# Kernel tuning notes

Hardware: AMD Instinct MI355X
Metric: run time of the kernel (lower is better)

Reference implementation:

```python
"""One layer of a bidirectional hybrid encoder trunk with parallel head groups.

Layer (pre-RMSNorm, plain residual adds):
  x = x + 1/2 * SwiGLU_1(RMSNorm(x))                      # macaron half-step FFN
  h = RMSNorm(x); z = h @ W_in                             # one combined input projection
  z -> [q | k | v | g] (retention head group) and [p] (pooling channel groups)
  retention: rotary q/k, bidirectional multi-scale decay, chunkwise recurrent form,
             per-head RMS norm, swish(g) output gate
  pooling  : 4 channel groups, centred mean over 2/4/8/16 positions minus self,
             per-group linear map, per-channel scale
  x = x + concat(retention, pooling) @ W_out               # one output projection
  x = x + 1/2 * SwiGLU_2(RMSNorm(x))                      # macaron half-step FFN
Final RMSNorm.

Inputs: x (BATCH, SEQ, D_MODEL) float32, positions (BATCH, SEQ) int32, per-layer
weights stacked over DEPTH. Output: (BATCH, SEQ, D_MODEL).
"""
import jax, jax.numpy as jnp
from jax import lax

D_MODEL = 4096
BATCH = 1
SEQ = 16384
DEPTH = 1

MIX_DIM = D_MODEL
RET_DIM = MIX_DIM // 2
POOL_DIM = MIX_DIM - RET_DIM
RET_HEADS = 8
RET_HEAD_DIM = RET_DIM // RET_HEADS
POOL_WINDOWS = (2, 4, 8, 16)
POOL_GROUPS = len(POOL_WINDOWS)
POOL_GROUP_DIM = POOL_DIM // POOL_GROUPS
PROJ_DIM = 4 * RET_DIM + POOL_DIM
D_FF = ((8 * D_MODEL // 3 + 255) // 256) * 256
CHUNK = 128
ROPE_BASE = 10000.0
EPS = 1e-6


def _rmsnorm(x, gain):
    xf = x.astype(jnp.float32)
    y = xf * lax.rsqrt(jnp.mean(xf * xf, axis=-1, keepdims=True) + EPS)
    return (y * gain.astype(jnp.float32)).astype(x.dtype)


def _swiglu(h, w_gate, w_up, w_down):
    return (jax.nn.silu(h @ w_gate) * (h @ w_up)) @ w_down


def _rotary(t, positions):
    d = t.shape[-1]
    freqs = 1.0 / (ROPE_BASE ** (jnp.arange(0, d, 2, dtype=jnp.float32) / d))
    ang = positions.astype(jnp.float32)[..., None] * freqs
    cos = jnp.cos(ang)[:, :, None, :]
    sin = jnp.sin(ang)[:, :, None, :]
    tf = t.astype(jnp.float32)
    t1, t2 = tf[..., : d // 2], tf[..., d // 2:]
    return jnp.concatenate([t1 * cos - t2 * sin, t1 * sin + t2 * cos], axis=-1)


def _retention_one_direction(q, k, v, log_gamma, include_diag):
    '''Chunkwise retention sum_{m<=n} gamma^(n-m) (q_n . k_m) v_m.
    q, k, v: (B, H, S, D) float32; log_gamma: (H,) float32 (negative).
    include_diag=False drops the m == n term.'''
    b, h, s, d = q.shape
    n_chunks = s // CHUNK

    def to_chunks(t):
        return t.reshape(b, h, n_chunks, CHUNK, t.shape[-1]).transpose(2, 0, 1, 3, 4)

    idx = jnp.arange(CHUNK, dtype=jnp.float32)
    rel = idx[:, None] - idx[None, :]
    mask = (rel >= 0) if include_diag else (rel > 0)
    lg = log_gamma[:, None, None]
    intra_decay = jnp.where(mask[None], jnp.exp(jnp.where(mask[None], rel[None], 0.0) * lg), 0.0)
    q_decay = jnp.exp((idx + 1.0)[None, :] * log_gamma[:, None])[..., None]
    k_decay = jnp.exp((CHUNK - 1.0 - idx)[None, :] * log_gamma[:, None])[..., None]
    chunk_decay = jnp.exp(CHUNK * log_gamma)[:, None, None]

    def step(state, qkv):
        qc, kc, vc = qkv
        scores = jnp.einsum('bhid,bhjd->bhij', qc, kc) * intra_decay
        inner = jnp.einsum('bhij,bhje->bhie', scores, vc)
        cross = jnp.einsum('bhid,bhde->bhie', qc * q_decay, state)
        state = state * chunk_decay + jnp.einsum('bhjd,bhje->bhde', kc * k_decay, vc)
        return state, inner + cross

    state0 = jnp.zeros((b, h, d, v.shape[-1]), jnp.float32)
    _, out = lax.scan(step, state0, (to_chunks(q), to_chunks(k), to_chunks(v)))
    return out.transpose(1, 2, 0, 3, 4).reshape(b, h, s, v.shape[-1])


def _bidirectional_retention(q, k, v, logit_fwd, logit_bwd):
    lg_f = jax.nn.log_sigmoid(logit_fwd.astype(jnp.float32))
    lg_b = jax.nn.log_sigmoid(logit_bwd.astype(jnp.float32))
    out_f = _retention_one_direction(q, k, v, lg_f, True)
    flip = lambda t: t[:, :, ::-1]
    out_b = flip(_retention_one_direction(flip(q), flip(k), flip(v), lg_b, False))
    return out_f + out_b


def _centred_mean_minus_self(p, window):
    b, s, c = p.shape
    cs = jnp.concatenate([jnp.zeros((b, 1, c), p.dtype), jnp.cumsum(p, axis=1)], axis=1)
    lo = window // 2
    hi = window - 1 - lo
    n = jnp.arange(s)
    start = jnp.clip(n - lo, 0, s)
    end = jnp.clip(n + hi + 1, 0, s)
    total = cs[:, end] - cs[:, start]
    count = (end - start).astype(p.dtype)
    return total / count[None, :, None] - p


def setup_inputs(seed: int = 0) -> dict:
    key = jax.random.key(seed)
    ks = jax.random.split(key, 24)
    f32 = jnp.float32

    def nrm(k, shape, fan_in):
        return jax.random.normal(k, shape, f32) * (fan_in ** -0.5)

    def gain(k, shape):
        return 1.0 + 0.02 * jax.random.normal(k, shape, f32)

    hh = jnp.arange(RET_HEADS, dtype=f32)
    gamma = 1.0 - jnp.exp2(-5.0 - hh)
    base_logit = jnp.log(gamma) - jnp.log1p(-gamma)

    x = jax.random.normal(ks[0], (BATCH, SEQ, D_MODEL), f32)
    positions = jnp.broadcast_to(jnp.arange(SEQ, dtype=jnp.int32)[None, :], (BATCH, SEQ))
    return {
        'x': x,
        'positions': positions,
        'ffn1_norm': gain(ks[1], (DEPTH, D_MODEL)),
        'ffn1_w_gate': nrm(ks[2], (DEPTH, D_MODEL, D_FF), D_MODEL),
        'ffn1_w_up': nrm(ks[3], (DEPTH, D_MODEL, D_FF), D_MODEL),
        'ffn1_w_down': nrm(ks[4], (DEPTH, D_FF, D_MODEL), D_FF),
        'mix_norm': gain(ks[5], (DEPTH, D_MODEL)),
        'w_in': nrm(ks[6], (DEPTH, D_MODEL, PROJ_DIM), D_MODEL),
        'ret_decay_fwd': base_logit[None] + 0.1 * jax.random.normal(ks[7], (DEPTH, RET_HEADS), f32),
        'ret_decay_bwd': base_logit[None] + 0.1 * jax.random.normal(ks[8], (DEPTH, RET_HEADS), f32),
        'ret_head_norm': gain(ks[9], (DEPTH, RET_DIM)),
        'pool_w': nrm(ks[10], (DEPTH, POOL_GROUPS, POOL_GROUP_DIM, POOL_GROUP_DIM), POOL_GROUP_DIM),
        'pool_scale': gain(ks[11], (DEPTH, POOL_DIM)),
        'w_out': nrm(ks[12], (DEPTH, MIX_DIM, D_MODEL), MIX_DIM),
        'ffn2_norm': gain(ks[13], (DEPTH, D_MODEL)),
        'ffn2_w_gate': nrm(ks[14], (DEPTH, D_MODEL, D_FF), D_MODEL),
        'ffn2_w_up': nrm(ks[15], (DEPTH, D_MODEL, D_FF), D_MODEL),
        'ffn2_w_down': nrm(ks[16], (DEPTH, D_FF, D_MODEL), D_FF),
        'final_norm': gain(ks[17], (D_MODEL,)),
    }


def reference(x, positions, ffn1_norm, ffn1_w_gate, ffn1_w_up, ffn1_w_down, mix_norm, w_in,
              ret_decay_fwd, ret_decay_bwd, ret_head_norm, pool_w, pool_scale, w_out,
              ffn2_norm, ffn2_w_gate, ffn2_w_up, ffn2_w_down, final_norm):
    b, s, _ = x.shape
    for layer in range(DEPTH):
        x = x + 0.5 * _swiglu(_rmsnorm(x, ffn1_norm[layer]), ffn1_w_gate[layer],
                              ffn1_w_up[layer], ffn1_w_down[layer])

        h = _rmsnorm(x, mix_norm[layer])
        z = h @ w_in[layer]
        q, k, v, g, p = jnp.split(z, [RET_DIM, 2 * RET_DIM, 3 * RET_DIM, 4 * RET_DIM], axis=-1)

        q = _rotary(q.reshape(b, s, RET_HEADS, RET_HEAD_DIM), positions)
        k = _rotary(k.reshape(b, s, RET_HEADS, RET_HEAD_DIM), positions) * (RET_HEAD_DIM ** -0.5)
        v = v.reshape(b, s, RET_HEADS, RET_HEAD_DIM).astype(jnp.float32)
        ret = _bidirectional_retention(q.transpose(0, 2, 1, 3), k.transpose(0, 2, 1, 3),
                                       v.transpose(0, 2, 1, 3),
                                       ret_decay_fwd[layer], ret_decay_bwd[layer])
        ret = ret.transpose(0, 2, 1, 3)
        ret = ret * lax.rsqrt(jnp.mean(ret * ret, axis=-1, keepdims=True) + EPS)
        ret = ret.reshape(b, s, RET_DIM) * ret_head_norm[layer].astype(jnp.float32)
        ret = (ret * jax.nn.silu(g.astype(jnp.float32))).astype(x.dtype)

        pf = p.astype(jnp.float32).reshape(b, s, POOL_GROUPS, POOL_GROUP_DIM)
        pooled = jnp.stack([_centred_mean_minus_self(pf[:, :, gi], w)
                            for gi, w in enumerate(POOL_WINDOWS)], axis=2)
        pool_out = jnp.einsum('bsgc,gcd->bsgd', pooled, pool_w[layer].astype(jnp.float32))
        pool_out = (pool_out.reshape(b, s, POOL_DIM) * pool_scale[layer].astype(jnp.float32)).astype(x.dtype)

        x = x + jnp.concatenate([ret, pool_out], axis=-1) @ w_out[layer]

        x = x + 0.5 * _swiglu(_rmsnorm(x, ffn2_norm[layer]), ffn2_w_gate[layer],
                              ffn2_w_up[layer], ffn2_w_down[layer])
    return _rmsnorm(x, final_norm)
```

## Files before the change

### kernel.hip

```cpp
#include <hip/hip_runtime.h>
#include <cstdio>
#include <cstdint>

namespace pg8 {
#define PG8_LAS __attribute__((address_space(3)))
typedef unsigned short bf16_t;
typedef short bf16x8 __attribute__((ext_vector_type(8)));
typedef float f32x4 __attribute__((ext_vector_type(4)));
typedef unsigned u32x4 __attribute__((ext_vector_type(4)));
constexpr int BM = 256, BK = 64, HALF = 128, HTB = HALF * BK * 2  , STAGE_BYTES = 8 * HTB, NXCD = 8, WGM = 8;

__host__ __device__ __forceinline__ int lds_byte(int r, int c) { const int st = (r >> 4) * 2 + (c >> 5), rr = r & 15, cc = c & 31, ob = rr * 64 + cc * 2; return st * 1024 + (ob ^ (((ob >> 9) & 1) << 5)); }
__host__ __device__ __forceinline__ void stage_rc(int b, int& R, int& C) { const int st = b / 1024, sb = b % 1024, swz = sb ^ (((sb >> 9) & 1) << 5); R = (st >> 1) * 16 + swz / 64; C = (st & 1) * 32 + (swz % 64) / 2; }
__host__ __device__ __forceinline__ int perm32(int rho) { const int n = rho >> 4, i = rho & 15; return 8 * (i >> 2) + 4 * n + (i & 3); }

struct Unit { int pm, pn, z; };
struct Gemm { const bf16_t* A; const bf16_t* Bt; int lda, ldb, K; };

struct SchedGrid {
    int nM, nN, nwg, G, c, wgm; size_t astep, bstep;
    __device__ __forceinline__ void init(int nM_, int nN_, int G_, int c_, int lda, int ldb, int wgm_ = WGM) { nM = nM_; nN = nN_; nwg = nM * nN; G = G_; c = c_; wgm = wgm_; astep = (size_t)BM * lda * 2; bstep = (size_t)BM * ldb * 2; }
    __device__ __forceinline__ bool next(int i, Unit& u) const {
        const long L = (long)i * G + c; if (L >= nwg) return false;
        int wgid = (int)L; { const int q = nwg / NXCD, r = nwg % NXCD, xcd = wgid % NXCD, off = wgid / NXCD; wgid = (xcd < r ? xcd * (q + 1) : r * (q + 1) + (xcd - r) * q) + off; }
        const int nig = wgm * nN, gid = wgid / nig, fm = gid * wgm, gsz = (nM - fm) < wgm ? (nM - fm) : wgm;
        u.pm = fm + ((wgid % nig) % gsz); u.pn = (wgid % nig) / gsz; u.z = 0; return true;
    }
    __device__ __forceinline__ size_t a_off(const Unit& u) const { return (size_t)u.pm * astep; }
    __device__ __forceinline__ size_t b_off(const Unit& u) const { return (size_t)u.pn * bstep; }
};

__device__ __forceinline__ unsigned cvt_pk_bf16(float lo, float hi) { unsigned r; asm volatile("v_cvt_pk_bf16_f32 %0, %1, %2" : "=v"(r) : "v"(lo), "v"(hi)); return r; }

template <class Epi, class Sched>
__device__ __forceinline__ void gemm_phase(PG8_LAS unsigned char* lds, const Gemm g, const Sched& S, const Epi& E) {
    const int tid = threadIdx.x, wid = __builtin_amdgcn_readfirstlane(tid >> 6), lane = tid & 63, wr = wid >> 2, wc = wid & 3, fr = lane & 15, fq = lane >> 4;
    int nt = g.K / BK; asm volatile("" : "+s"(nt));
    unsigned voffA[2], voffB[2];
#pragma unroll
    for (int i = 0; i < 2; ++i) { int R, C; stage_rc(tid * 16 + i * 8192, R, C); const int Rb = (R & ~31) + perm32(R & 31);
        voffA[i] = (unsigned)(R * g.lda + C) * 2u; voffB[i] = (unsigned)(Rb * g.ldb + C) * 2u; }
    const size_t kstep = (size_t)(BK * 2);
    const size_t hstepA = (size_t)HALF * g.lda * 2, hstepB = (size_t)HALF * g.ldb * 2;
    const unsigned ldsw = (unsigned)wid * 1024u;
    const int aoff = lds_byte(wr * 64 + fr, fq * 8), boff = lds_byte(wc * 32 + fr, fq * 8);
#define PG8_SA(b, h) (((b) * 2 + (h)) * HTB)
#define PG8_SB(b, h) ((4 + (b) * 2 + (h)) * HTB)
#define PG8_STAGE(bufoff, gbase, voff) do { _Pragma("unroll") for (int _i = 0; _i < 2; ++_i) \
        __builtin_amdgcn_global_load_lds((const unsigned*)((const char*)(gbase) + (voff)[_i]), (PG8_LAS unsigned*)(lds + (bufoff) + ldsw + _i * 8192), 16, 0, 0); } while (0)
#define PG8_LDA(dst, b, h) do { _Pragma("unroll") for (int m = 0; m < 4; ++m) _Pragma("unroll") for (int k = 0; k < 2; ++k) dst[m][k] = *(const PG8_LAS bf16x8*)(lds + PG8_SA(b, h) + aoff + m * 2048 + k * 1024); } while (0)
#define PG8_LDB(dst, b, h) do { _Pragma("unroll") for (int n = 0; n < 2; ++n) _Pragma("unroll") for (int k = 0; k < 2; ++k) dst[n][k] = *(const PG8_LAS bf16x8*)(lds + PG8_SB(b, h) + boff + n * 2048 + k * 1024); } while (0)
#define PG8_MMA(ai, bj, At, Bt) do { __builtin_amdgcn_s_setprio(1); _Pragma("unroll") for (int m = 0; m < 4; ++m) _Pragma("unroll") for (int n = 0; n < 2; ++n) _Pragma("unroll") for (int k = 0; k < 2; ++k) \
        acc[ai][bj][m][n] = __builtin_amdgcn_mfma_f32_16x16x32_bf16(Bt[n][k], At[m][k], acc[ai][bj][m][n], 0, 0, 0); __builtin_amdgcn_s_setprio(0); } while (0)
#define PG8_WAIT_V(n) asm volatile("s_waitcnt vmcnt(" #n ")" ::: "memory")
#define PG8_WAIT_L(n) asm volatile("s_waitcnt lgkmcnt(" #n ")" ::: "memory")
#define PG8_BAR __builtin_amdgcn_s_barrier()
#define PG8_SCHED __builtin_amdgcn_sched_barrier(0)
    Unit cur, nxt; int ui = 0;
    if (!S.next(0, cur)) return;
    f32x4 acc[2][2][4][2];
#pragma unroll
    for (int a = 0; a < 2; ++a)
#pragma unroll
        for (int b = 0; b < 2; ++b)
#pragma unroll
            for (int m = 0; m < 4; ++m)
#pragma unroll
                for (int n = 0; n < 2; ++n) acc[a][b][m][n] = (f32x4){0.f, 0.f, 0.f, 0.f};
    bf16x8 At[4][2], B0[2][2], B1[2][2];
    const char* cA = (const char*)g.A + S.a_off(cur); const char* cB = (const char*)g.Bt + S.b_off(cur);
    PG8_STAGE(PG8_SB(0, 0), cB, voffB); PG8_STAGE(PG8_SB(0, 1), cB + hstepB, voffB); PG8_STAGE(PG8_SA(0, 0), cA, voffA); PG8_STAGE(PG8_SA(0, 1), cA + hstepA, voffA);
    if (wr == 1) PG8_BAR;
    PG8_WAIT_V(2); PG8_BAR;
    PG8_STAGE(PG8_SB(1, 0), cB + kstep, voffB); PG8_STAGE(PG8_SA(1, 0), cA + kstep, voffA); PG8_STAGE(PG8_SB(1, 1), cB + hstepB + kstep, voffB);
    PG8_WAIT_V(6); PG8_BAR;
    for (;;) {
        const bool has_next = S.next(ui + 1, nxt);
        const char* nA = has_next ? (const char*)g.A + S.a_off(nxt) : cA; const char* nB = has_next ? (const char*)g.Bt + S.b_off(nxt) : cB;
        for (int t = 0; t < nt; t += 2) {
            const bool last = (t == nt - 2);
            const char* a1 = cA + (size_t)(t + 1) * kstep;
            const char* a2 = last ? nA : cA + (size_t)(t + 2) * kstep; const char* b2 = last ? nB : cB + (size_t)(t + 2) * kstep;
            const char* a3 = a2 + kstep; const char* b3 = b2 + kstep;
            PG8_LDB(B0, 0, 0); PG8_LDB(B1, 0, 1); PG8_SCHED; PG8_LDA(At, 0, 0); PG8_STAGE(PG8_SA(1, 1), a1 + hstepA, voffA);
            PG8_WAIT_V(8); PG8_WAIT_L(0); PG8_BAR; PG8_MMA(0, 0, At, B0); PG8_MMA(0, 1, At, B1); PG8_BAR; PG8_SCHED;
            PG8_LDA(At, 0, 1); PG8_STAGE(PG8_SB(0, 0), b2, voffB); PG8_STAGE(PG8_SB(0, 1), b2 + hstepB, voffB); PG8_STAGE(PG8_SA(0, 0), a2, voffA);
            PG8_WAIT_V(8); PG8_WAIT_L(0); PG8_BAR; PG8_MMA(1, 0, At, B0); PG8_MMA(1, 1, At, B1); PG8_BAR; PG8_SCHED;
            PG8_LDB(B0, 1, 0); PG8_LDB(B1, 1, 1); PG8_SCHED; PG8_LDA(At, 1, 0); PG8_STAGE(PG8_SA(0, 1), a2 + hstepA, voffA);
            PG8_WAIT_V(8); PG8_WAIT_L(0); PG8_BAR; PG8_MMA(0, 0, At, B0); PG8_MMA(0, 1, At, B1); PG8_BAR; PG8_SCHED;
            PG8_LDA(At, 1, 1); PG8_STAGE(PG8_SB(1, 0), b3, voffB); PG8_STAGE(PG8_SB(1, 1), b3 + hstepB, voffB); PG8_STAGE(PG8_SA(1, 0), a3, voffA);
            PG8_WAIT_V(8); PG8_WAIT_L(0); PG8_BAR; PG8_MMA(1, 0, At, B0); PG8_MMA(1, 1, At, B1); PG8_BAR; PG8_SCHED;
        }
        if (wr == 0) PG8_BAR;
        { int fr2 = fr, fq2 = fq; asm volatile("" : "+v"(fr2), "+v"(fq2));
          E(acc, cur, wr, wc, fr2, fq2); }
        if (!has_next) break;
#pragma unroll
        for (int a = 0; a < 2; ++a)
#pragma unroll
            for (int b = 0; b < 2; ++b)
#pragma unroll
                for (int m = 0; m < 4; ++m)
#pragma unroll
                    for (int n = 0; n < 2; ++n) acc[a][b][m][n] = (f32x4){0.f, 0.f, 0.f, 0.f};
        cur = nxt; cA = nA; cB = nB; ++ui;
        if (wr == 1) PG8_BAR;
    }
    PG8_WAIT_V(0);
    PG8_BAR;
#undef PG8_SA
#undef PG8_SB
#undef PG8_STAGE
#undef PG8_LDA
#undef PG8_LDB
#undef PG8_MMA
#undef PG8_WAIT_V
#undef PG8_WAIT_L
#undef PG8_BAR
#undef PG8_SCHED
}
}

constexpr int NWAVES = 8;
constexpr int S_ = 16384, DM = 4096, FF = 11008, PROJ = 10240, RD = 2048, NH = 8, HD = 256, CH = 256, NCH = S_ / CH, PD = 2048;
constexpr float EPS = 1e-6f;
constexpr int KCAT = 768;

constexpr size_t MiB = 1u << 20;
constexpr size_t WS_CTL = 0, CTL_ZERO_BYTES = 1 * MiB;
constexpr size_t WS_TAB = 1 * MiB;
constexpr size_t WS_CS = 2 * MiB;
constexpr size_t WS_WPOOL = 18 * MiB;
constexpr size_t WS_WIN = 20 * MiB, WS_WOUT = 100 * MiB, WS_WGU2 = 132 * MiB, WS_WD2 = 304 * MiB;
constexpr size_t WS_XB = 390 * MiB;
constexpr size_t WS_WGU1 = 518 * MiB, WS_WD1 = 690 * MiB, WS_ACT = 776 * MiB;
constexpr size_t WS_QROW = 518 * MiB, WS_KROW = 582 * MiB, WS_KDT = 646 * MiB  , WS_GS = 774 * MiB, WS_PB = 838 * MiB, WS_POOLED = 902 * MiB;
constexpr size_t WS_ACAT = 966 * MiB, WS_BCAT = 1158 * MiB, WS_END = 1350 * MiB;
constexpr size_t WS_MIX = 1350 * MiB, WS_END2 = 1478 * MiB;
static_assert(WS_WIN + (size_t)PROJ * DM * 2 <= WS_WOUT && WS_WOUT + (size_t)DM * DM * 2 <= WS_WGU2 && WS_WGU2 + (size_t)2 * FF * DM * 2 <= WS_WD2 && WS_WD2 + (size_t)DM * FF * 2 <= WS_XB, "weights map");
static_assert(WS_XB + (size_t)S_ * DM * 2 <= WS_WGU1 && WS_WGU1 + (size_t)2 * FF * DM * 2 <= WS_WD1 && WS_WD1 + (size_t)DM * FF * 2 <= WS_ACT && WS_ACT + (size_t)S_ * FF * 2 <= WS_END, "ffn map");
static_assert(WS_ACAT + (size_t)NH * S_ * KCAT * 2 <= WS_BCAT && WS_BCAT + (size_t)NH * NCH * HD * KCAT * 2 <= WS_END && WS_POOLED + (size_t)S_ * PD * 2 <= WS_ACAT, "mixer map");
constexpr int CW_BAR = 4096;
constexpr int CW_RSQ = 16384;

constexpr int RING_OFF = 0, RING_BYTES = 131072;
constexpr int LDS_BYTES = 147456;
constexpr int EPI_SCR_OFF = 135168;
constexpr int MISC_OFF = LDS_BYTES - 256;
constexpr int TR_LD = 65, TR_BYTES = 64 * TR_LD * 4;
static_assert(NWAVES * TR_BYTES <= EPI_SCR_OFF + 4096 && EPI_SCR_OFF + 4096 <= MISC_OFF, "LDS map");

#define GAS __attribute__((address_space(1)))
#define LAS __attribute__((address_space(3)))
typedef unsigned short bf16;
typedef unsigned v4u __attribute__((ext_vector_type(4)));
typedef unsigned v2u __attribute__((ext_vector_type(2)));
typedef float f32x4 __attribute__((ext_vector_type(4)));
typedef GAS unsigned gu32;
#define RLX_AGENT __ATOMIC_RELAXED, __HIP_MEMORY_SCOPE_AGENT
#define LDS_WAIT() asm volatile("s_waitcnt lgkmcnt(0)" ::: "memory")
#define VM_WAIT() asm volatile("s_waitcnt vmcnt(0)" ::: "memory")
__device__ __forceinline__ unsigned f2bf(float f) { unsigned u = __builtin_bit_cast(unsigned, f); return (u + 0x7fffu + ((u >> 16) & 1u)) >> 16; }
// ... 113 lines not shown
#pragma unroll
        for (int ai = 0; ai < 2; ++ai)
#pragma unroll
            for (int m = 0; m < 4; ++m) { const int row = row0 + ai * 128 + m * 16; const size_t off = (size_t)row * DM + col0; float ss = 0.f;
#pragma unroll
                for (int bj = 0; bj < 2; ++bj) { accv v0, v1; unpack8(xo[ai][m][bj], v0, v1);
                    v0 = v0 + acc[ai][bj][m][0] * scale; v1 = v1 + acc[ai][bj][m][1] * scale;
                    ss += (v0[0] * v0[0] + v0[1] * v0[1]) + (v0[2] * v0[2] + v0[3] * v0[3]) + (v1[0] * v1[0] + v1[1] * v1[1]) + (v1[2] * v1[2] + v1[3] * v1[3]);
                    *(v4u*)(xs + off + bj * 128) = pack8(v0, v1); }
                ss += __shfl_xor(ss, 16); ss += __shfl_xor(ss, 32);
                if (fq == 0) atomicAdd(rowsq + row, ss); }
    }
};

__device__ __forceinline__ float dpp_xor1(float v) { return __builtin_bit_cast(float, __builtin_amdgcn_mov_dpp(__builtin_bit_cast(int, v), 0xB1, 0xF, 0xF, true)); }
__device__ __forceinline__ void tstore2(bf16* p, float x0, float x1, bool odd) {
    const float recv = dpp_xor1(odd ? x0 : x1);
    *(unsigned*)p = pk2(odd ? recv : x0, odd ? x1 : recv);
}
struct EpiZ {
    static constexpr bool PERM = true;
    const float* rowsq; const float* cs; const float* l2tab;
    bf16 *qrow, *krow, *kdt, *gs, *pb, *acat, *bcat;
    __device__ __forceinline__ void operator()(const accv (&acc)[2][2][4][2], const Unit& u, int wr, int wc, int fr, int fq) const {
        const int type = u.pn >> 3, h = u.pn & 7, c = u.pm;
        const int i0 = wr * 64 + fr, d1 = wc * 32 + 8 * fq;
        const bool odd = (fr & 1) != 0;
        float rsv[2][4];
#pragma unroll
        for (int ai = 0; ai < 2; ++ai)
#pragma unroll
            for (int m = 0; m < 4; ++m) rsv[ai][m] = rowsq[c * 256 + i0 + ai * 128 + m * 16];
#pragma unroll
        for (int ai = 0; ai < 2; ++ai)
#pragma unroll
            for (int m = 0; m < 4; ++m) rsv[ai][m] = 1.0f / sqrtf(rsv[ai][m] * (1.0f / DM) + EPS);
        if (type <= 1) {
            float l2a = l2tab[h], l2b = l2tab[8 + h];
            accv tc[2][2], ts[2][2];
            { const size_t o = (size_t)(c * 256 + i0) * 128 + d1; tc[0][0] = *(const accv*)(cs + o); tc[0][1] = *(const accv*)(cs + o + 4); ts[0][0] = *(const accv*)(cs + (size_t)S_ * 128 + o); ts[0][1] = *(const accv*)(cs + (size_t)S_ * 128 + o + 4); }
#pragma unroll
            for (int ai = 0; ai < 2; ++ai)
#pragma unroll
                for (int m = 0; m < 4; ++m) { const int g = ai * 4 + m, cb = g & 1, i = i0 + ai * 128 + m * 16, s = c * 256 + i;
                    if (g < 7) { const int in = i0 + ((g + 1) >> 2) * 128 + ((g + 1) & 3) * 16; const size_t o = (size_t)(c * 256 + in) * 128 + d1;
                        tc[cb ^ 1][0] = *(const accv*)(cs + o); tc[cb ^ 1][1] = *(const accv*)(cs + o + 4); ts[cb ^ 1][0] = *(const accv*)(cs + (size_t)S_ * 128 + o); ts[cb ^ 1][1] = *(const accv*)(cs + (size_t)S_ * 128 + o + 4); }
                    const float rs = rsv[ai][m];
                    accv r1[2], r2[2];
                    r1[0] = acc[ai][0][m][0] * tc[cb][0] - acc[ai][1][m][0] * ts[cb][0]; r1[1] = acc[ai][0][m][1] * tc[cb][1] - acc[ai][1][m][1] * ts[cb][1];
                    r2[0] = acc[ai][0][m][0] * ts[cb][0] + acc[ai][1][m][0] * tc[cb][0]; r2[1] = acc[ai][0][m][1] * ts[cb][1] + acc[ai][1][m][1] * tc[cb][1];
                    if (type == 0) {
                        const size_t o = (size_t)s * RD + h * 256 + d1;
                        *(v4u*)(qrow + o) = pack8(r1[0] * rs, r1[1] * rs); *(v4u*)(qrow + o + 128) = pack8(r2[0] * rs, r2[1] * rs);
                        const float sf = rs * fast_exp2(l2a * (float)(i + 1)), sb = rs * fast_exp2(l2b * (float)(CH - i));
                        const size_t oa = ((size_t)h * S_ + s) * KCAT + 256 + d1;
                        *(v4u*)(acat + oa) = pack8(r1[0] * sf, r1[1] * sf); *(v4u*)(acat + oa + 128) = pack8(r2[0] * sf, r2[1] * sf);
                        *(v4u*)(acat + oa + 256) = pack8(r1[0] * sb, r1[1] * sb); *(v4u*)(acat + oa + 384) = pack8(r2[0] * sb, r2[1] * sb);
                    } else {
                        const float rk = rs * 0.0625f;
                        const size_t o = (size_t)s * RD + h * 256 + d1;
                        *(v4u*)(krow + o) = pack8(r1[0] * rk, r1[1] * rk); *(v4u*)(krow + o + 128) = pack8(r2[0] * rk, r2[1] * rk);
                        const float sf = rk * fast_exp2(l2a * (float)(CH - 1 - i)), sb = rk * fast_exp2(l2b * (float)i);
                        bf16* tf = kdt + ((size_t)h * 256 + d1 + (odd ? 1 : 0)) * S_ + s - (odd ? 1 : 0); bf16* tb = tf + (size_t)RD * S_;
#pragma unroll
                        for (int n = 0; n < 2; ++n)
#pragma unroll
                            for (int j = 0; j < 4; j += 2) { const size_t t = (size_t)(4 * n + j) * S_;
                                tstore2(tf + t, r1[n][j] * sf, r1[n][j + 1] * sf, odd); tstore2(tf + t + (size_t)128 * S_, r2[n][j] * sf, r2[n][j + 1] * sf, odd);
                                tstore2(tb + t, r1[n][j] * sb, r1[n][j + 1] * sb, odd); tstore2(tb + t + (size_t)128 * S_, r2[n][j] * sb, r2[n][j + 1] * sb, odd); }
                    }
                    asm volatile("" : "+v"(l2a), "+v"(l2b) :: "memory"); }
        } else if (type == 2) {
            bf16* base = bcat + ((size_t)(h * NCH + c) * 256 + d1 + (odd ? 1 : 0)) * KCAT - (odd ? 1 : 0);
#pragma unroll
            for (int ai = 0; ai < 2; ++ai)
#pragma unroll
                for (int m = 0; m < 4; ++m) { const int i = i0 + ai * 128 + m * 16; const float rs = rsv[ai][m];
#pragma unroll
                    for (int bj = 0; bj < 2; ++bj)
#pragma unroll
                        for (int n = 0; n < 2; ++n)
#pragma unroll
                            for (int j = 0; j < 4; j += 2) tstore2(base + (size_t)(bj * 128 + 4 * n + j) * KCAT + i, acc[ai][bj][m][n][j] * rs, acc[ai][bj][m][n][j + 1] * rs, odd); }
        } else {
            bf16* dst = (type == 3) ? gs : pb;
#pragma unroll
            for (int ai = 0; ai < 2; ++ai)
#pragma unroll
                for (int m = 0; m < 4; ++m) { const int i = i0 + ai * 128 + m * 16, s = c * 256 + i; const float rs = rsv[ai][m];
#pragma unroll
                    for (int bj = 0; bj < 2; ++bj) { accv v0 = acc[ai][bj][m][0] * rs, v1 = acc[ai][bj][m][1] * rs;
                        if (type == 3) {
#pragma unroll
                            for (int j = 0; j < 4; ++j) { v0[j] = silu_f(v0[j]); v1[j] = silu_f(v1[j]); } }
                        *(v4u*)(dst + (size_t)s * RD + h * 256 + bj * 128 + d1) = pack8(v0, v1); } }
        }
    }
};

struct EpiKV {
    static constexpr bool PERM = true;
    bf16* bcat;
    __device__ __forceinline__ void operator()(const accv (&acc)[2][2][4][2], const Unit& u, int wr, int wc, int fr, int fq) const {
        bf16* base = bcat + ((size_t)(u.pn * NCH + u.pm) * 256) * KCAT + 256 + 256 * u.z + wc * 32 + 8 * fq;
        const int r0 = wr * 64 + fr;
#pragma unroll
        for (int ai = 0; ai < 2; ++ai)
#pragma unroll
            for (int m = 0; m < 4; ++m) { bf16* rp = base + (size_t)(r0 + ai * 128 + m * 16) * KCAT;
#pragma unroll
                for (int bj = 0; bj < 2; ++bj) *(v4u*)(rp + bj * 128) = pack8(acc[ai][bj][m][0], acc[ai][bj][m][1]); }
    }
};

struct EpiS {
    static constexpr bool PERM = true;
    const float* l2tab; bf16* acat;
    __device__ __forceinline__ void operator()(const accv (&acc)[2][2][4][2], const Unit& u, int wr, int wc, int fr, int fq) const {
        const int h = u.pn, c = u.pm;
        float l2a = l2tab[h], l2b = l2tab[8 + h];
        const int i0 = wr * 64 + fr, j0 = wc * 32 + 8 * fq;
        bf16* base = acat + ((size_t)h * S_ + (size_t)c * 256) * KCAT + j0;
#pragma unroll
        for (int ai = 0; ai < 2; ++ai)
#pragma unroll
            for (int m = 0; m < 4; ++m) { const int i = i0 + ai * 128 + m * 16;
#pragma unroll
                for (int bj = 0; bj < 2; ++bj) { accv v[2];
#pragma unroll
                    for (int n = 0; n < 2; ++n)
#pragma unroll
                        for (int j = 0; j < 4; ++j) { const float dd = (float)(i - (bj * 128 + j0 + 4 * n + j)); const float e = l2a * fmaxf(dd, 0.f) - l2b * fminf(dd, 0.f); v[n][j] = acc[ai][bj][m][n][j] * fast_exp2(e); }
                    *(v4u*)(base + (size_t)i * KCAT + bj * 128) = pack8(v[0], v[1]); }
                asm volatile("" : "+v"(l2a), "+v"(l2b) :: "memory"); }
    }
};

struct EpiPool {
    static constexpr bool PERM = true;
    const float* pscale; bf16* mix;
    __device__ __forceinline__ void operator()(const accv (&acc)[2][2][4][2], const Unit& u, int wr, int wc, int fr, int fq) const {
        const int row0 = u.pm * 256 + wr * 64 + fr, colp = u.pn * 256 + wc * 32 + 8 * fq;
        accv sc[2][2];
#pragma unroll
        for (int bj = 0; bj < 2; ++bj)
#pragma unroll
            for (int n = 0; n < 2; ++n) sc[bj][n] = *(const accv*)(pscale + colp + bj * 128 + 4 * n);
#pragma unroll
        for (int ai = 0; ai < 2; ++ai)
#pragma unroll
            for (int m = 0; m < 4; ++m) { bf16* rp = mix + (size_t)(row0 + ai * 128 + m * 16) * DM + RD + colp;
#pragma unroll
                for (int bj = 0; bj < 2; ++bj) *(v4u*)(rp + bj * 128) = pack8(acc[ai][bj][m][0] * sc[bj][0], acc[ai][bj][m][1] * sc[bj][1]); }
    }
};

struct EpiOut {
    static constexpr bool PERM = true;
    const float* hnorm; const bf16* gs; bf16* mix; LAS float* scr;
    __device__ __forceinline__ void operator()(const accv (&acc)[2][2][4][2], const Unit& u, int wr, int wc, int fr, int fq) const {
        const int h = u.pn, c = u.pm; const int i0 = wr * 64 + fr, e0 = wc * 32 + 8 * fq;
#pragma unroll
        for (int ai = 0; ai < 2; ++ai)
#pragma unroll
            for (int m = 0; m < 4; ++m) { float ss = 0.f;
#pragma unroll
                for (int bj = 0; bj < 2; ++bj)
#pragma unroll
                    for (int n = 0; n < 2; ++n) { const accv x = acc[ai][bj][m][n]; ss += (x[0] * x[0] + x[1] * x[1]) + (x[2] * x[2] + x[3] * x[3]); }
                ss += __shfl_xor(ss, 16); ss += __shfl_xor(ss, 32);
                if (fq == 0) scr[(i0 + ai * 128 + m * 16) * 4 + wc] = ss; }
        asm volatile("s_waitcnt lgkmcnt(0)" ::: "memory"); __builtin_amdgcn_s_barrier(); asm volatile("" ::: "memory");
        accv hn[2][2];
#pragma unroll
        for (int bj = 0; bj < 2; ++bj)
#pragma unroll
            for (int n = 0; n < 2; ++n) hn[bj][n] = *(const accv*)(hnorm + h * 256 + bj * 128 + e0 + 4 * n);
#pragma unroll
        for (int ai = 0; ai < 2; ++ai)
#pragma unroll
            for (int m = 0; m < 4; ++m) { const int i = i0 + ai * 128 + m * 16; const accv p = *(const LAS accv*)(scr + i * 4);
                const float rn = 1.0f / sqrtf(((p[0] + p[1]) + (p[2] + p[3])) * (1.0f / HD) + EPS);
                const size_t o = (size_t)(c * 256 + i) * RD + h * 256 + e0;
#pragma unroll
                for (int bj = 0; bj < 2; ++bj) { const v4u gv = *(const v4u*)(gs + o + bj * 128);
                    accv g0, g1; g0[0] = bf2f(gv.x & 0xffffu); g0[1] = bf2f(gv.x >> 16); g0[2] = bf2f(gv.y & 0xffffu); g0[3] = bf2f(gv.y >> 16);
                    g1[0] = bf2f(gv.z & 0xffffu); g1[1] = bf2f(gv.z >> 16); g1[2] = bf2f(gv.w & 0xffffu); g1[3] = bf2f(gv.w >> 16);
                    *(v4u*)(mix + (size_t)(c * 256 + i) * DM + h * 256 + bj * 128 + e0) = pack8(acc[ai][bj][m][0] * rn * hn[bj][0] * g0, acc[ai][bj][m][1] * rn * hn[bj][1] * g1); } }
        asm volatile("s_waitcnt lgkmcnt(0)" ::: "memory"); __builtin_amdgcn_s_barrier(); asm volatile("" ::: "memory");
    }
};

struct SchedKV {
    int G, c;
    __device__ __forceinline__ bool next(int i, Unit& u) const { const int L = i * G + c; if (L >= NH * NCH * 2) return false; u.z = L & 1; u.pm = (L >> 1) & (NCH - 1); u.pn = L >> 7; return true; }
    __device__ __forceinline__ size_t a_off(const Unit& u) const { return ((size_t)(u.pn * NCH + u.pm) * 256 * KCAT) * 2; }
    __device__ __forceinline__ size_t b_off(const Unit& u) const { return ((size_t)u.z * RD * S_ + (size_t)u.pn * 256 * S_ + (size_t)u.pm * 256) * 2; }
};
struct SchedS {
    int G, c;
    __device__ __forceinline__ bool next(int i, Unit& u) const { const int L = i * G + c; if (L >= NH * NCH) return false; u.z = 0; u.pm = L & (NCH - 1); u.pn = L >> 6; return true; }
    __device__ __forceinline__ size_t a_off(const Unit& u) const { return ((size_t)u.pm * 256 * RD + (size_t)u.pn * 256) * 2; }
    __device__ __forceinline__ size_t b_off(const Unit& u) const { return a_off(u); }
};
struct SchedPool {
    int G, c;
    __device__ __forceinline__ bool next(int i, Unit& u) const { const int L = i * G + c; if (L >= NCH * 8) return false; u.z = 0; u.pn = L & 7; u.pm = L >> 3; return true; }
    __device__ __forceinline__ size_t a_off(const Unit& u) const { return ((size_t)u.pm * 256 * PD + (size_t)(u.pn >> 1) * 512) * 2; }
    __device__ __forceinline__ size_t b_off(const Unit& u) const { return ((size_t)u.pn * 256 * 512) * 2; }
};
struct SchedOut {
    int G, c;
    __device__ __forceinline__ bool next(int i, Unit& u) const { const int L = i * G + c; if (L >= NH * NCH) return false; u.z = 0; u.pm = L & (NCH - 1); u.pn = L >> 6; return true; }
    __device__ __forceinline__ size_t a_off(const Unit& u) const { return (((size_t)u.pn * S_ + (size_t)u.pm * 256) * KCAT) * 2; }
    __device__ __forceinline__ size_t b_off(const Unit& u) const { return ((size_t)(u.pn * NCH + u.pm) * 256 * KCAT) * 2; }
};

struct Frame {
    LAS unsigned char* lds;
    volatile LAS unsigned* MISC;
    int tid, lane, wave, G;
};

__device__ __forceinline__ float wave_sum(float v) {
#pragma unroll
    for (int o = 1; o < 64; o <<= 1) v += __shfl_xor(v, o);
    return v;
}

__device__ __forceinline__ void tr_matrix(Frame& F, const float* __restrict__ W, int K, int N, const float* __restrict__ gain, bf16* WT, int blk, int dblk, int doff, int gwi, int ngw) {
    LAS float* scr = (LAS float*)(F.lds + F.wave * TR_BYTES);
    const int nblk = N / 64, nitems = (K / 64) * nblk, lane = F.lane;
    const int lr = lane >> 4, lc = (lane & 15) * 4;
    int it = gwi; if (it >= nitems) return;
    f32x4 v[16]; float gs[16];
    int k0 = 64 * (it / nblk), n0 = 64 * (it % nblk);
#pragma unroll
    for (int i = 0; i < 16; ++i) { v[i] = *(const f32x4*)(W + (size_t)(k0 + lr + 4 * i) * N + n0 + lc); gs[i] = gain ? gain[k0 + lr + 4 * i] : 1.0f; }
    for (;;) {
#pragma unroll
        for (int i = 0; i < 16; ++i) { LAS float* d = scr + (lr + 4 * i) * TR_LD + lc; d[0] = v[i][0] * gs[i]; d[1] = v[i][1] * gs[i]; d[2] = v[i][2] * gs[i]; d[3] = v[i][3] * gs[i]; }
        const int ck0 = k0, cn0 = n0; const int itn = it + ngw; const bool more = itn < nitems;
        if (more) { k0 = 64 * (itn / nblk); n0 = 64 * (itn % nblk);
#pragma unroll
            for (int i = 0; i < 16; ++i) { v[i] = *(const f32x4*)(W + (size_t)(k0 + lr + 4 * i) * N + n0 + lc); gs[i] = gain ? gain[k0 + lr + 4 * i] : 1.0f; } }
        LDS_WAIT(); asm volatile("" ::: "memory");
        const int cc = lane & 7;
        const int drow0 = (cn0 / blk) * dblk + doff + (cn0 % blk);
#pragma unroll
        for (int j = 0; j < 8; ++j) { const int n = (lane >> 3) + 8 * j; const LAS float* sp = scr + (8 * cc) * TR_LD + n;
            float t[8];
#pragma unroll
            for (int q = 0; q < 8; ++q) t[q] = sp[q * TR_LD];
            v4u o; o.x = pk2t(t[0], t[1]); o.y = pk2t(t[2], t[3]); o.z = pk2t(t[4], t[5]); o.w = pk2t(t[6], t[7]);
            *(v4u*)(WT + (size_t)(drow0 + n) * K + ck0 + 8 * cc) = o; }
        LDS_WAIT(); asm volatile("" ::: "memory");
        if (!more) break;
        it = itn;
    }
}

template <int W> __device__ __forceinline__ void pooled_block(const bf16* __restrict__ pbuf, bf16* __restrict__ pooled, int s0, int cv) {
    constexpr int RB = 8, LO = W / 2, HI = W - 1 - LO, NR = RB + W - 1;
    v4u raw[NR];
#pragma unroll
    for (int q = 0; q < NR; ++q) { const int r = s0 - LO + q; const int rc = r < 0 ? 0 : (r >= S_ ? S_ - 1 : r); raw[q] = *(const v4u*)(pbuf + (size_t)rc * PD + cv * 8); }
#pragma unroll
// ... 135 lines not shown
        float* cst = (float*)(ws + WS_CS); const int* pos = GP(const int, ap->pos);
        for (int t = gt; t < S_ * 128; t += NGT) { const int s = t >> 7, i = t & 127;
            const float pw = (float)pow(10000.0, (double)((float)i * (1.0f / 128.0f))); const float fr = 1.0f / pw;
            const float ang = (float)pos[s] * fr;
            const double rev = (double)ang * 0.15915494309189533577; const float fr_rev = (float)(rev - rint(rev));
            cst[t] = __builtin_amdgcn_cosf(fr_rev); cst[(size_t)S_ * 128 + t] = __builtin_amdgcn_sinf(fr_rev); }
    }
    SEAM(0);

    PHASE(1) { PHASE_ENV;
        pg8::Gemm g{xb, (const bf16*)(ws + WS_WGU1), DM, DM, DM}; pg8::SchedGrid S; S.init(S_ / 256, 2 * FF / 256, F.G, (int)blockIdx.x, DM, DM);
        EpiGateUp E{rsq, (bf16*)(ws + WS_ACT)};
        pg8::gemm_phase(F.lds + RING_OFF, g, S, E);
        if (!rep) {
            const int nun = (S_ / 256) * (2 * FF / 256), rem = nun % F.G, first = rem, nidle = F.G - first;
            if ((int)blockIdx.x >= first) { const int gwi = ((int)blockIdx.x - first) * NWAVES + F.wave, ngw = nidle * NWAVES;
                tr_matrix(F, AIN(IN_WIN), DM, PROJ, AIN(IN_MIXN), (bf16*)(ws + WS_WIN), PROJ, 0, 0, gwi, ngw);
                tr_matrix(F, AIN(IN_WOUT), DM, DM, nullptr, (bf16*)(ws + WS_WOUT), DM, 0, 0, gwi, ngw); }
        }
    }
    SEAM(1);
    PHASE(2) { PHASE_ENV;
        pg8::Gemm g{(const bf16*)(ws + WS_ACT), (const bf16*)(ws + WS_WD1), FF, FF, FF}; pg8::SchedGrid S; S.init(S_ / 256, DM / 256, F.G, (int)blockIdx.x, FF, FF, 2);
        EpiResid E{rep ? (bf16*)(ws + WS_ACAT) : xb, rep ? dum_rs : rsq + S_, 0.5f};
        pg8::gemm_phase(F.lds + RING_OFF, g, S, E);
    }
    SEAM(2);
    PHASE(3) { PHASE_ENV;
        pg8::Gemm g{xb, (const bf16*)(ws + WS_WIN), DM, DM, DM}; pg8::SchedGrid S; S.init(S_ / 256, PROJ / 256, F.G, (int)blockIdx.x, DM, DM);
        EpiZ E{rsq + S_, (const float*)(ws + WS_CS), (const float*)(ws + WS_TAB), (bf16*)(ws + WS_QROW), (bf16*)(ws + WS_KROW), (bf16*)(ws + WS_KDT), (bf16*)(ws + WS_GS), (bf16*)(ws + WS_PB),
               (bf16*)(ws + WS_ACAT), (bf16*)(ws + WS_BCAT)};
        pg8::gemm_phase(F.lds + RING_OFF, g, S, E);
    }
    SEAM(3);
    PHASE(4) { PHASE_ENV;
        if (SUBON(1)) {   const bf16* pbuf = (const bf16*)(ws + WS_PB); bf16* pooled = (bf16*)(ws + WS_POOLED);
            for (int t = gt; t < (S_ / 8) * (PD / 8); t += NGT) { const int s0 = (t >> 8) * 8, cv = t & 255, grp = cv >> 6;
                if (grp == 0) pooled_block<2>(pbuf, pooled, s0, cv); else if (grp == 1) pooled_block<4>(pbuf, pooled, s0, cv);
                else if (grp == 2) pooled_block<8>(pbuf, pooled, s0, cv); else pooled_block<16>(pbuf, pooled, s0, cv); }
            VM_WAIT(); __syncthreads();
        }
        if (SUBON(2)) {   pg8::Gemm g{(const bf16*)(ws + WS_BCAT), (const bf16*)(ws + WS_KDT), KCAT, S_, CH}; SchedKV S{F.G, (int)blockIdx.x};
            EpiKV E{(bf16*)(ws + WS_BCAT)};
            pg8::gemm_phase(F.lds + RING_OFF, g, S, E); }
        if (SUBON(3)) {   pg8::Gemm g{(const bf16*)(ws + WS_QROW), (const bf16*)(ws + WS_KROW), RD, RD, HD}; SchedS S{F.G, (int)blockIdx.x};
            EpiS E{(const float*)(ws + WS_TAB), (bf16*)(ws + WS_ACAT)};
            pg8::gemm_phase(F.lds + RING_OFF, g, S, E); }
    }
    SEAM(4);
    PHASE(5) { PHASE_ENV;
        if (!rep) {   bf16* bcat = (bf16*)(ws + WS_BCAT);
            for (int t = gt; t < 2 * NH * HD * (HD / 8); t += NGT) { const int dir = t >> 16, rem = t & 65535, h = rem >> 13, e = (rem >> 5) & 255, dv = rem & 31;
                const float l2 = ((const float*)(ws + WS_TAB))[dir * 8 + h]; const float dC = fast_exp2(l2 * (float)CH);
                bf16* p0 = bcat + ((size_t)(h * NCH) * 256 + e) * KCAT + 256 + 256 * dir + dv * 8; const size_t cstep = (size_t)256 * KCAT;
                float run[8];
#pragma unroll
                for (int j = 0; j < 8; ++j) run[j] = 0.f;
#pragma unroll 1
                for (int cb = 0; cb < NCH; cb += 8) { v4u kv[8];
#pragma unroll
                    for (int q = 0; q < 8; ++q) { const int c = dir ? (NCH - 1 - (cb + q)) : (cb + q); kv[q] = *(const v4u*)(p0 + (size_t)c * cstep); }
#pragma unroll
                    for (int q = 0; q < 8; ++q) { const int c = dir ? (NCH - 1 - (cb + q)) : (cb + q);
                        v4u o; o.x = pk2(run[0], run[1]); o.y = pk2(run[2], run[3]); o.z = pk2(run[4], run[5]); o.w = pk2(run[6], run[7]);
                        *(v4u*)(p0 + (size_t)c * cstep) = o;
                        run[0] = run[0] * dC + bf2f(kv[q].x & 0xffffu); run[1] = run[1] * dC + bf2f(kv[q].x >> 16); run[2] = run[2] * dC + bf2f(kv[q].y & 0xffffu); run[3] = run[3] * dC + bf2f(kv[q].y >> 16);
                        run[4] = run[4] * dC + bf2f(kv[q].z & 0xffffu); run[5] = run[5] * dC + bf2f(kv[q].z >> 16); run[6] = run[6] * dC + bf2f(kv[q].w & 0xffffu); run[7] = run[7] * dC + bf2f(kv[q].w >> 16); } } }
            VM_WAIT(); __syncthreads();
        }
        {   pg8::Gemm g{(const bf16*)(ws + WS_POOLED), (const bf16*)(ws + WS_WPOOL), PD, 512, 512}; SchedPool S{F.G, (int)blockIdx.x};
            EpiPool E{AIN(IN_PSCALE), (bf16*)(ws + WS_MIX)};
            pg8::gemm_phase(F.lds + RING_OFF, g, S, E); }
    }
    SEAM(5);
    PHASE(6) { PHASE_ENV;
        pg8::Gemm g{(const bf16*)(ws + WS_ACAT), (const bf16*)(ws + WS_BCAT), KCAT, KCAT, KCAT}; SchedOut S{F.G, (int)blockIdx.x};
        EpiOut E{AIN(IN_HNORM), (const bf16*)(ws + WS_GS), (bf16*)(ws + WS_MIX), (LAS float*)(F.lds + EPI_SCR_OFF)};
        pg8::gemm_phase(F.lds + RING_OFF, g, S, E);
    }
    SEAM(6);
    PHASE(7) { PHASE_ENV;
        pg8::Gemm g{(const bf16*)(ws + WS_MIX), (const bf16*)(ws + WS_WOUT), DM, DM, DM}; pg8::SchedGrid S; S.init(S_ / 256, DM / 256, F.G, (int)blockIdx.x, DM, DM);
        EpiResid E{rep ? (bf16*)(ws + WS_ACAT) : xb, rep ? dum_rs : rsq + 2 * S_, 1.0f};
        pg8::gemm_phase(F.lds + RING_OFF, g, S, E);
    }
    SEAM(7);
    PHASE(8) { PHASE_ENV;
        pg8::Gemm g{xb, (const bf16*)(ws + WS_WGU2), DM, DM, DM}; pg8::SchedGrid S; S.init(S_ / 256, 2 * FF / 256, F.G, (int)blockIdx.x, DM, DM);
        EpiGateUp E{rsq + 2 * S_, (bf16*)(ws + WS_ACT)};
        pg8::gemm_phase(F.lds + RING_OFF, g, S, E);
    }
    SEAM(8);
    PHASE(9) { PHASE_ENV;
        pg8::Gemm g{(const bf16*)(ws + WS_ACT), (const bf16*)(ws + WS_WD2), FF, FF, FF}; pg8::SchedGrid S; S.init(S_ / 256, DM / 256, F.G, (int)blockIdx.x, FF, FF, 2);
        EpiResid E{rep ? (bf16*)(ws + WS_WGU1) : xb, rep ? dum_rs : rsq + 3 * S_, 0.5f};
        pg8::gemm_phase(F.lds + RING_OFF, g, S, E);
    }
    SEAM(9);
    PHASE(10) { PHASE_ENV;
        const float* fn = AIN(IN_FINN);
        const unsigned tmo = __hip_atomic_load((unsigned*)(ws + WS_CTL) + CW_BAR + XB_TMO, RLX_AGENT);
        for (int m = gw; m < S_; m += NGW) { float rs = 1.0f / sqrtf(rsq[3 * S_ + m] * (1.0f / DM) + EPS);
            if (tmo) rs = __builtin_nanf("");
            const v4u* xr = (const v4u*)(xb + (size_t)m * DM) + F.lane; f32x4* orow = (f32x4*)(xres + (size_t)m * DM);
            v4u xw[8];
#pragma unroll
            for (int j = 0; j < 8; ++j) xw[j] = xr[64 * j];
            asm volatile("" ::: "memory");
#pragma unroll
            for (int j = 0; j < 8; ++j) { accv a, b; unpack8(xw[j], a, b);
                const f32x4 g0 = *((const f32x4*)fn + 2 * (F.lane + 64 * j)), g1 = *((const f32x4*)fn + 2 * (F.lane + 64 * j) + 1);
                orow[2 * (F.lane + 64 * j)] = a * rs * g0; orow[2 * (F.lane + 64 * j) + 1] = b * rs * g1; } }
    }
#undef IN
#undef SEAM
}

#ifndef MK_N_LAUNCHES
#define MK_N_LAUNCHES 1
#endif
extern "C" void kernel_launch(void* const* d_in, const int* in_sizes, int n_in, void* d_out, int out_size, void* d_ws, size_t ws_size, hipStream_t stream) {
    static int grid = 0;
    if (grid == 0) {
        if (n_in != 19 || in_sizes[0] != S_ * DM || out_size != S_ * DM || ws_size < WS_END2) { fprintf(stderr, "kernel_launch: unexpected shapes (n_in %d, in0 %d, out %d, ws %zu); nothing launched\n", n_in, n_in > 0 ? in_sizes[0] : -1, out_size, ws_size); grid = -1; return; }
        int dev = 0, cus = 0, per_cu = 0;
        if (hipGetDevice(&dev) != hipSuccess || hipDeviceGetAttribute(&cus, hipDeviceAttributeMultiprocessorCount, dev) != hipSuccess) { fprintf(stderr, "kernel_launch: device query failed\n"); grid = -1; return; }
        if (hipFuncSetAttribute((const void*)fwd_kernel, hipFuncAttributeMaxDynamicSharedMemorySize, LDS_BYTES) != hipSuccess) { fprintf(stderr, "kernel_launch: hipFuncSetAttribute failed\n"); grid = -1; return; }
        if (hipOccupancyMaxActiveBlocksPerMultiprocessor(&per_cu, (const void*)fwd_kernel, NWAVES * 64, LDS_BYTES) != hipSuccess || per_cu < 1) { fprintf(stderr, "kernel_launch: occupancy query reports %d workgroups per CU\n", per_cu); per_cu = 1; }
        (void)hipGetLastError();
        grid = cus;
    }
// ... 15 lines not shown
```

Baseline: 9.420 ms.

## Reuse q rows for retention output GEMM instead of materialising decay-scaled copies

The phase-6 output GEMM no longer reads a concatenated A operand that held decay-prescaled q copies. It reads the q row buffer twice for the two cross-chunk segments and the intra-chunk scores from a compact buffer. The per-row decay factors are applied to the accumulators at segment boundaries via a new seg_scale hook, and the B-side layout offsets in the KV and scan phases are reshuffled to match. This removes the writes of two scaled q copies and shrinks the score buffer stride. In exchange it adds accumulator rescaling inside the K loop, and rescaling by a ratio of exponentials carries some precision risk.

```diff
diff --git a/kernel.hip b/kernel.hip
--- a/kernel.hip
+++ b/kernel.hip
@@ -15,7 +15,7 @@
 __host__ __device__ __forceinline__ int perm32(int rho) { const int n = rho >> 4, i = rho & 15; return 8 * (i >> 2) + 4 * n + (i & 3); }
 
 struct Unit { int pm, pn, z; };
-struct Gemm { const bf16_t* A; const bf16_t* Bt; int lda, ldb, K; };
+struct Gemm { const bf16_t* A; const bf16_t* Bt; int lda, ldb, K; const bf16_t* A2; };
 
 struct SchedGrid {
     int nM, nN, nwg, G, c, wgm; size_t astep, bstep;
@@ -32,7 +32,7 @@
 
 __device__ __forceinline__ unsigned cvt_pk_bf16(float lo, float hi) { unsigned r; asm volatile("v_cvt_pk_bf16_f32 %0, %1, %2" : "=v"(r) : "v"(lo), "v"(hi)); return r; }
 
-template <class Epi, class Sched>
+template <class Epi, class Sched, bool SEG3 = false>
 __device__ __forceinline__ void gemm_phase(PG8_LAS unsigned char* lds, const Gemm g, const Sched& S, const Epi& E) {
     const int tid = threadIdx.x, wid = __builtin_amdgcn_readfirstlane(tid >> 6), lane = tid & 63, wr = wid >> 2, wc = wid & 3, fr = lane & 15, fq = lane >> 4;
     int nt = g.K / BK; asm volatile("" : "+s"(nt));
@@ -69,6 +69,8 @@
                 for (int n = 0; n < 2; ++n) acc[a][b][m][n] = (f32x4){0.f, 0.f, 0.f, 0.f};
     bf16x8 At[4][2], B0[2][2], B1[2][2];
     const char* cA = (const char*)g.A + S.a_off(cur); const char* cB = (const char*)g.Bt + S.b_off(cur);
+    const char* cA2 = SEG3 ? (const char*)g.A2 + S.a_off(cur) : nullptr;
+#define PG8_ATILE(t_) (SEG3 ? (((t_) < 8) ? cA + (size_t)((t_) & 3) * kstep : cA2 + (size_t)((t_) - 8) * kstep) : cA + (size_t)(t_) * kstep)
     PG8_STAGE(PG8_SB(0, 0), cB, voffB); PG8_STAGE(PG8_SB(0, 1), cB + hstepB, voffB); PG8_STAGE(PG8_SA(0, 0), cA, voffA); PG8_STAGE(PG8_SA(0, 1), cA + hstepA, voffA);
     if (wr == 1) PG8_BAR;
     PG8_WAIT_V(2); PG8_BAR;
@@ -79,9 +81,10 @@
         const char* nA = has_next ? (const char*)g.A + S.a_off(nxt) : cA; const char* nB = has_next ? (const char*)g.Bt + S.b_off(nxt) : cB;
         for (int t = 0; t < nt; t += 2) {
             const bool last = (t == nt - 2);
-            const char* a1 = cA + (size_t)(t + 1) * kstep;
-            const char* a2 = last ? nA : cA + (size_t)(t + 2) * kstep; const char* b2 = last ? nB : cB + (size_t)(t + 2) * kstep;
+            const char* a1 = PG8_ATILE(t + 1);
+            const char* a2 = last ? nA : PG8_ATILE(t + 2); const char* b2 = last ? nB : cB + (size_t)(t + 2) * kstep;
             const char* a3 = a2 + kstep; const char* b3 = b2 + kstep;
+            if constexpr (SEG3) { if (t == 4 || t == 8) E.seg_scale(acc, cur, t, wr, fr); }
             PG8_LDB(B0, 0, 0); PG8_LDB(B1, 0, 1); PG8_SCHED; PG8_LDA(At, 0, 0); PG8_STAGE(PG8_SA(1, 1), a1 + hstepA, voffA);
             PG8_WAIT_V(8); PG8_WAIT_L(0); PG8_BAR; PG8_MMA(0, 0, At, B0); PG8_MMA(0, 1, At, B1); PG8_BAR; PG8_SCHED;
             PG8_LDA(At, 0, 1); PG8_STAGE(PG8_SB(0, 0), b2, voffB); PG8_STAGE(PG8_SB(0, 1), b2 + hstepB, voffB); PG8_STAGE(PG8_SA(0, 0), a2, voffA);
@@ -103,11 +106,12 @@
                 for (int m = 0; m < 4; ++m)
 #pragma unroll
                     for (int n = 0; n < 2; ++n) acc[a][b][m][n] = (f32x4){0.f, 0.f, 0.f, 0.f};
-        cur = nxt; cA = nA; cB = nB; ++ui;
+        cur = nxt; cA = nA; cB = nB; ++ui; if constexpr (SEG3) cA2 = (const char*)g.A2 + S.a_off(cur);
         if (wr == 1) PG8_BAR;
     }
     PG8_WAIT_V(0);
     PG8_BAR;
+#undef PG8_ATILE
 #undef PG8_SA
 #undef PG8_SB
 #undef PG8_STAGE
@@ -327,10 +331,6 @@
                     if (type == 0) {
                         const size_t o = (size_t)s * RD + h * 256 + d1;
                         *(v4u*)(qrow + o) = pack8(r1[0] * rs, r1[1] * rs); *(v4u*)(qrow + o + 128) = pack8(r2[0] * rs, r2[1] * rs);
-                        const float sf = rs * fast_exp2(l2a * (float)(i + 1)), sb = rs * fast_exp2(l2b * (float)(CH - i));
-                        const size_t oa = ((size_t)h * S_ + s) * KCAT + 256 + d1;
-                        *(v4u*)(acat + oa) = pack8(r1[0] * sf, r1[1] * sf); *(v4u*)(acat + oa + 128) = pack8(r2[0] * sf, r2[1] * sf);
-                        *(v4u*)(acat + oa + 256) = pack8(r1[0] * sb, r1[1] * sb); *(v4u*)(acat + oa + 384) = pack8(r2[0] * sb, r2[1] * sb);
                     } else {
                         const float rk = rs * 0.0625f;
                         const size_t o = (size_t)s * RD + h * 256 + d1;
@@ -346,7 +346,7 @@
                     }
                     asm volatile("" : "+v"(l2a), "+v"(l2b) :: "memory"); }
         } else if (type == 2) {
-            bf16* base = bcat + ((size_t)(h * NCH + c) * 256 + d1 + (odd ? 1 : 0)) * KCAT - (odd ? 1 : 0);
+            bf16* base = bcat + ((size_t)(h * NCH + c) * 256 + d1 + (odd ? 1 : 0)) * KCAT + 512 - (odd ? 1 : 0);
 #pragma unroll
             for (int ai = 0; ai < 2; ++ai)
 #pragma unroll
@@ -377,7 +377,7 @@
     static constexpr bool PERM = true;
     bf16* bcat;
     __device__ __forceinline__ void operator()(const accv (&acc)[2][2][4][2], const Unit& u, int wr, int wc, int fr, int fq) const {
-        bf16* base = bcat + ((size_t)(u.pn * NCH + u.pm) * 256) * KCAT + 256 + 256 * u.z + wc * 32 + 8 * fq;
+        bf16* base = bcat + ((size_t)(u.pn * NCH + u.pm) * 256) * KCAT + 256 - 256 * u.z + wc * 32 + 8 * fq;
         const int r0 = wr * 64 + fr;
 #pragma unroll
         for (int ai = 0; ai < 2; ++ai)
@@ -395,7 +395,7 @@
         const int h = u.pn, c = u.pm;
         float l2a = l2tab[h], l2b = l2tab[8 + h];
         const int i0 = wr * 64 + fr, j0 = wc * 32 + 8 * fq;
-        bf16* base = acat + ((size_t)h * S_ + (size_t)c * 256) * KCAT + j0;
+        bf16* base = acat + (size_t)c * 256 * RD + h * 256 + j0;
 #pragma unroll
         for (int ai = 0; ai < 2; ++ai)
 #pragma unroll
@@ -406,7 +406,7 @@
                     for (int n = 0; n < 2; ++n)
 #pragma unroll
                         for (int j = 0; j < 4; ++j) { const float dd = (float)(i - (bj * 128 + j0 + 4 * n + j)); const float e = l2a * fmaxf(dd, 0.f) - l2b * fminf(dd, 0.f); v[n][j] = acc[ai][bj][m][n][j] * fast_exp2(e); }
-                    *(v4u*)(base + (size_t)i * KCAT + bj * 128) = pack8(v[0], v[1]); }
+                    *(v4u*)(base + (size_t)i * RD + bj * 128) = pack8(v[0], v[1]); }
                 asm volatile("" : "+v"(l2a), "+v"(l2b) :: "memory"); }
     }
 };
@@ -432,7 +432,19 @@
 
 struct EpiOut {
     static constexpr bool PERM = true;
-    const float* hnorm; const bf16* gs; bf16* mix; LAS float* scr;
+    const float* hnorm; const bf16* gs; bf16* mix; LAS float* scr; const float* l2tab;
+    __device__ __forceinline__ void seg_scale(accv (&acc)[2][2][4][2], const Unit& u, int t, int wr, int fr) const {
+        const float l2a = l2tab[u.pn], l2b = l2tab[8 + u.pn]; const int i0 = wr * 64 + fr;
+#pragma unroll
+        for (int ai = 0; ai < 2; ++ai)
+#pragma unroll
+            for (int m = 0; m < 4; ++m) { const float i = (float)(i0 + ai * 128 + m * 16);
+                const float e = (t == 4) ? (l2b * ((float)CH - i) - l2a * (i + 1.0f)) : (l2a * (i + 1.0f)); const float f = fast_exp2(e);
+#pragma unroll
+                for (int bj = 0; bj < 2; ++bj)
+#pragma unroll
+                    for (int n = 0; n < 2; ++n) acc[ai][bj][m][n] *= f; }
+    }
     __device__ __forceinline__ void operator()(const accv (&acc)[2][2][4][2], const Unit& u, int wr, int wc, int fr, int fq) const {
         const int h = u.pn, c = u.pm; const int i0 = wr * 64 + fr, e0 = wc * 32 + 8 * fq;
 #pragma unroll
@@ -469,7 +481,7 @@
 struct SchedKV {
     int G, c;
     __device__ __forceinline__ bool next(int i, Unit& u) const { const int L = i * G + c; if (L >= NH * NCH * 2) return false; u.z = L & 1; u.pm = (L >> 1) & (NCH - 1); u.pn = L >> 7; return true; }
-    __device__ __forceinline__ size_t a_off(const Unit& u) const { return ((size_t)(u.pn * NCH + u.pm) * 256 * KCAT) * 2; }
+    __device__ __forceinline__ size_t a_off(const Unit& u) const { return ((size_t)(u.pn * NCH + u.pm) * 256 * KCAT + 512) * 2; }
     __device__ __forceinline__ size_t b_off(const Unit& u) const { return ((size_t)u.z * RD * S_ + (size_t)u.pn * 256 * S_ + (size_t)u.pm * 256) * 2; }
 };
 struct SchedS {
@@ -487,7 +499,7 @@
 struct SchedOut {
     int G, c;
     __device__ __forceinline__ bool next(int i, Unit& u) const { const int L = i * G + c; if (L >= NH * NCH) return false; u.z = 0; u.pm = L & (NCH - 1); u.pn = L >> 6; return true; }
-    __device__ __forceinline__ size_t a_off(const Unit& u) const { return (((size_t)u.pn * S_ + (size_t)u.pm * 256) * KCAT) * 2; }
+    __device__ __forceinline__ size_t a_off(const Unit& u) const { return ((size_t)u.pm * 256 * RD + (size_t)u.pn * 256) * 2; }
     __device__ __forceinline__ size_t b_off(const Unit& u) const { return ((size_t)(u.pn * NCH + u.pm) * 256 * KCAT) * 2; }
 };
 
@@ -729,7 +741,7 @@
         if (!rep) {   bf16* bcat = (bf16*)(ws + WS_BCAT);
             for (int t = gt; t < 2 * NH * HD * (HD / 8); t += NGT) { const int dir = t >> 16, rem = t & 65535, h = rem >> 13, e = (rem >> 5) & 255, dv = rem & 31;
                 const float l2 = ((const float*)(ws + WS_TAB))[dir * 8 + h]; const float dC = fast_exp2(l2 * (float)CH);
-                bf16* p0 = bcat + ((size_t)(h * NCH) * 256 + e) * KCAT + 256 + 256 * dir + dv * 8; const size_t cstep = (size_t)256 * KCAT;
+                bf16* p0 = bcat + ((size_t)(h * NCH) * 256 + e) * KCAT + 256 - 256 * dir + dv * 8; const size_t cstep = (size_t)256 * KCAT;
                 float run[8];
 #pragma unroll
                 for (int j = 0; j < 8; ++j) run[j] = 0.f;
@@ -751,9 +763,9 @@
     }
     SEAM(5);
     PHASE(6) { PHASE_ENV;
-        pg8::Gemm g{(const bf16*)(ws + WS_ACAT), (const bf16*)(ws + WS_BCAT), KCAT, KCAT, KCAT}; SchedOut S{F.G, (int)blockIdx.x};
-        EpiOut E{AIN(IN_HNORM), (const bf16*)(ws + WS_GS), (bf16*)(ws + WS_MIX), (LAS float*)(F.lds + EPI_SCR_OFF)};
-        pg8::gemm_phase(F.lds + RING_OFF, g, S, E);
+        pg8::Gemm g{(const bf16*)(ws + WS_QROW), (const bf16*)(ws + WS_BCAT), RD, KCAT, KCAT, (const bf16*)(ws + WS_ACAT)}; SchedOut S{F.G, (int)blockIdx.x};
+        EpiOut E{AIN(IN_HNORM), (const bf16*)(ws + WS_GS), (bf16*)(ws + WS_MIX), (LAS float*)(F.lds + EPI_SCR_OFF), (const float*)(ws + WS_TAB)};
+        pg8::gemm_phase<EpiOut, SchedOut, true>(F.lds + RING_OFF, g, S, E);
     }
     SEAM(6);
     PHASE(7) { PHASE_ENV;
```

Result: no change. 9.342 ms (-0.8%).
